# Performance work log

Measured on AMD Instinct MI355X. Metric: run time of the kernel, lower is better.

Reference implementation:

```python
import jax, jax.numpy as jnp
from jax import lax
import numpy as np

D_MODEL = 1024
BATCH = 32
SEQ = 256
DEPTH = 4
DEC_BATCH = 8
DEC_SEQ = 2048
PAST_LEN = 256

GRID_W = 64
HEAD_DIM = 64
CONV_CH = D_MODEL // 4
CONV_K = 31
ATTN_W = (D_MODEL - CONV_CH) // 2
GQA_HEADS = ATTN_W // HEAD_DIM
GQA_KV_HEADS = GQA_HEADS // 3
GQA_GROUP = GQA_HEADS // GQA_KV_HEADS
NA_HEADS = ATTN_W // HEAD_DIM
D_FF = 4 * D_MODEL
NA_WIN_R = 8
NA_WIN_C = 16
NA_CB = 16
NA_KC = NA_CB + NA_WIN_C
Q_BLOCK = 128
ROPE_THETA = 10000.0
EPS = 1e-6
NEG_INF = -1e30


def _rms(x, g):
    xf = x.astype(jnp.float32)
    y = xf * lax.rsqrt(jnp.mean(xf * xf, axis=-1, keepdims=True) + EPS)
    return (y * g.astype(jnp.float32)).astype(x.dtype)


def _layer_norm(x, g, b):
    xf = x.astype(jnp.float32)
    mu = jnp.mean(xf, axis=-1, keepdims=True)
    var = jnp.mean(jnp.square(xf - mu), axis=-1, keepdims=True)
    y = (xf - mu) * lax.rsqrt(var + EPS)
    return (y * g.astype(jnp.float32) + b.astype(jnp.float32)).astype(x.dtype)


def _modulation(cvec, w, b):
    m = (jax.nn.silu(cvec) @ w + b)[:, None, :]
    return jnp.split(m, 6, axis=-1)


def _axial_rope(x):
    n = x.shape[1]
    t = jnp.arange(n)
    positions = ((t // GRID_W).astype(jnp.float32), (t % GRID_W).astype(jnp.float32))
    half = HEAD_DIM // 2
    quarter = half // 2
    inv = 1.0 / (ROPE_THETA ** (jnp.arange(quarter, dtype=jnp.float32) * 2.0 / half))
    xf = x.astype(jnp.float32)
    parts = []
    for axis_i, p in enumerate(positions):
        seg = xf[..., axis_i * half:(axis_i + 1) * half]
        ang = p[:, None] * inv[None, :]
        cos = jnp.cos(ang)[None, :, None, :]
        sin = jnp.sin(ang)[None, :, None, :]
        s1, s2 = seg[..., :quarter], seg[..., quarter:]
        parts.append(s1 * cos - s2 * sin)
        parts.append(s2 * cos + s1 * sin)
    return jnp.concatenate(parts, axis=-1).astype(x.dtype)


def _blocked_attention(q, k, v):
    B, Lq, Hkv, G, Dh = q.shape
    nb = Lq // Q_BLOCK
    qb = jnp.moveaxis(q.reshape(B, nb, Q_BLOCK, Hkv, G, Dh), 1, 0)
    scale = Dh ** -0.5

    def one(qblk):
        s = jnp.einsum('bqhgd,bkhd->bhgqk', qblk, k, preferred_element_type=jnp.float32) * scale
        p = jax.nn.softmax(s, axis=-1).astype(v.dtype)
        return jnp.einsum('bhgqk,bkhd->bqhgd', p, v)

    out = lax.map(one, qb)
    return jnp.moveaxis(out, 0, 1).reshape(B, Lq, Hkv * G * Dh)


def _neighborhood_attention(q, k, v, kc, vc, rpb):
    B, S, H, Dh = q.shape
    rows = S // GRID_W
    wr = min(NA_WIN_R, rows)
    ncb = GRID_W // NA_CB
    qg = q.reshape(B, rows, ncb, NA_CB, H, Dh)
    kg = k.reshape(B, rows, GRID_W, H, Dh)
    vg = v.reshape(B, rows, GRID_W, H, Dh)
    m = np.arange(ncb)
    qcols = m[:, None] * NA_CB + np.arange(NA_CB)[None, :]
    kb = np.clip(m * NA_CB - NA_WIN_C // 2, 0, GRID_W - NA_KC)
    kcols = kb[:, None] + np.arange(NA_KC)[None, :]
    cs = np.clip(qcols - NA_WIN_C // 2, 0, GRID_W - NA_WIN_C)
    col_mask = (kcols[:, None, :] >= cs[..., None]) & (kcols[:, None, :] < cs[..., None] + NA_WIN_C)
    col_off = np.clip(kcols[:, None, :] - qcols[..., None] + NA_WIN_C - 1, 0, 2 * NA_WIN_C - 2)
    col_bias = rpb.astype(jnp.float32)[:, :, col_off]
    scale = Dh ** -0.5

    def one_row(r):
        rs = jnp.clip(r - wr // 2, 0, rows - wr)
        kr = lax.dynamic_slice_in_dim(kg, rs, wr, axis=1)[:, :, kcols]
        vr = lax.dynamic_slice_in_dim(vg, rs, wr, axis=1)[:, :, kcols]
        qr = lax.dynamic_index_in_dim(qg, r, axis=1, keepdims=False)
        row_off = rs + jnp.arange(wr) - r + NA_WIN_R - 1
        bias = jnp.take(col_bias, row_off, axis=1).transpose(0, 2, 3, 1, 4)
        s_loc = jnp.einsum('bmqhd,bamkhd->bhmqak', qr, kr, preferred_element_type=jnp.float32) * scale + bias[None]
        s_loc = jnp.where(col_mask[None, None, :, :, None, :], s_loc, NEG_INF)
        s_loc = s_loc.reshape(B, H, ncb, NA_CB, wr * NA_KC)
        s_ctx = jnp.einsum('bmqhd,bkhd->bhmqk', qr, kc, preferred_element_type=jnp.float32) * scale
        p = jax.nn.softmax(jnp.concatenate([s_loc, s_ctx], axis=-1), axis=-1).astype(v.dtype)
        p_loc = p[..., :wr * NA_KC].reshape(B, H, ncb, NA_CB, wr, NA_KC)
        p_ctx = p[..., wr * NA_KC:]
        return (jnp.einsum('bhmqak,bamkhd->bmqhd', p_loc, vr)
                + jnp.einsum('bhmqk,bkhd->bmqhd', p_ctx, vc))

    out = lax.map(one_row, jnp.arange(rows))
    return jnp.moveaxis(out, 0, 1).reshape(B, S, H * Dh)


def _conv_module(u, dw_w, dw_b, ln_g, ln_b):
    a, g = jnp.split(u, 2, axis=-1)
    h = a * jax.nn.sigmoid(g)
    h = lax.conv_general_dilated(h, dw_w[:, None, :], window_strides=(1,),
                                 padding=[(CONV_K // 2, CONV_K // 2)],
                                 dimension_numbers=('NWC', 'WIO', 'NWC'),
                                 feature_group_count=CONV_CH) + dw_b
    return jax.nn.silu(_layer_norm(h, ln_g, ln_b))


def _layer(x, mod, lw, ctx):
    (n1, n2, w_in, dw_w, dw_b, ln_g, ln_b, aqg, akg, nqg, nkg, rpb, w_out, w1, w2) = lw
    sh1, sc1, g1, sh2, sc2, g2 = mod
    B, L, _ = x.shape
    h = _rms(x, n1) * (1 + sc1) + sh1
    sizes = [2 * CONV_CH, GQA_HEADS * HEAD_DIM, GQA_KV_HEADS * HEAD_DIM, GQA_KV_HEADS * HEAD_DIM,
             NA_HEADS * HEAD_DIM, NA_HEADS * HEAD_DIM, NA_HEADS * HEAD_DIM]
    idx = [int(s) for s in np.cumsum(sizes)[:-1]]
    u_conv, qa, ka, va, qn, kn, vn = jnp.split(h @ w_in, idx, axis=-1)
    a_out = _conv_module(u_conv, dw_w, dw_b, ln_g, ln_b)
    qa = _rms(qa.reshape(B, L, GQA_HEADS, HEAD_DIM), aqg)
    ka = _rms(ka.reshape(B, L, GQA_KV_HEADS, HEAD_DIM), akg)
    va = va.reshape(B, L, GQA_KV_HEADS, HEAD_DIM)
    qn = _rms(qn.reshape(B, L, NA_HEADS, HEAD_DIM), nqg)
    kn = _rms(kn.reshape(B, L, NA_HEADS, HEAD_DIM), nkg)
    vn = vn.reshape(B, L, NA_HEADS, HEAD_DIM)
    if ctx is None:
        b_out = _blocked_attention(qa.reshape(B, L, GQA_KV_HEADS, GQA_GROUP, HEAD_DIM), ka, va)
        c_out = _blocked_attention(qn[:, :, :, None, :], kn, vn)
        new_ctx = (ka, va, kn, vn)
    else:
        ck_a, cv_a, ck_n, cv_n = ctx
        qa = _axial_rope(qa)
        ka = _axial_rope(ka)
        b_out = _blocked_attention(qa.reshape(B, L, GQA_KV_HEADS, GQA_GROUP, HEAD_DIM),
                                   jnp.concatenate([ka, ck_a], axis=1),
                                   jnp.concatenate([va, cv_a], axis=1))
        c_out = _neighborhood_attention(qn, kn, vn, ck_n, cv_n, rpb)
        new_ctx = None
    x = x + g1 * (jnp.concatenate([a_out, b_out, c_out], axis=-1) @ w_out)
    h = _rms(x, n2) * (1 + sc2) + sh2
    x = x + g2 * (jnp.square(jax.nn.relu(h @ w1)) @ w2)
    return x, new_ctx


def setup_inputs(seed: int = 0) -> dict:
    key = jax.random.key(seed)
    ks = jax.random.split(key, 32)
    f32 = jnp.float32
    nrm = lambda k, shape, s: jax.random.normal(k, shape, f32) * s
    D = D_MODEL
    in_w = 2 * CONV_CH + (GQA_HEADS + 2 * GQA_KV_HEADS) * HEAD_DIM + 3 * NA_HEADS * HEAD_DIM
    return {
        'x_prompt': nrm(ks[0], (BATCH, SEQ, D), 1.0),
        'x_sample': nrm(ks[1], (DEC_BATCH, DEC_SEQ, D), 1.0),
        'cache_attn_k': nrm(ks[2], (DEC_BATCH, DEPTH, PAST_LEN, GQA_KV_HEADS, HEAD_DIM), 1.0),
        'cache_attn_v': nrm(ks[3], (DEC_BATCH, DEPTH, PAST_LEN, GQA_KV_HEADS, HEAD_DIM), 1.0),
        'cache_na_k': nrm(ks[4], (DEC_BATCH, DEPTH, PAST_LEN, NA_HEADS, HEAD_DIM), 1.0),
        'cache_na_v': nrm(ks[5], (DEC_BATCH, DEPTH, PAST_LEN, NA_HEADS, HEAD_DIM), 1.0),
        'c': nrm(ks[6], (DEC_BATCH, D), 1.0),
        'c_ctx': nrm(ks[7], (D,), 1.0),
        'ada_w': nrm(ks[8], (DEPTH, D, 6 * D), 0.5 * D ** -0.5),
        'ada_b': nrm(ks[9], (DEPTH, 6 * D), 0.02),
        'norm1_g': 1.0 + nrm(ks[10], (DEPTH, D), 0.05),
        'norm2_g': 1.0 + nrm(ks[11], (DEPTH, D), 0.05),
        'w_in': nrm(ks[12], (DEPTH, D, in_w), D ** -0.5),
        'conv_dw_w': nrm(ks[13], (DEPTH, CONV_K, CONV_CH), CONV_K ** -0.5),
        'conv_dw_b': nrm(ks[14], (DEPTH, CONV_CH), 0.02),
        'conv_ln_g': 1.0 + nrm(ks[15], (DEPTH, CONV_CH), 0.05),
        'conv_ln_b': nrm(ks[16], (DEPTH, CONV_CH), 0.02),
        'attn_q_g': 1.0 + nrm(ks[17], (DEPTH, HEAD_DIM), 0.05),
        'attn_k_g': 1.0 + nrm(ks[18], (DEPTH, HEAD_DIM), 0.05),
        'na_q_g': 1.0 + nrm(ks[19], (DEPTH, HEAD_DIM), 0.05),
        'na_k_g': 1.0 + nrm(ks[20], (DEPTH, HEAD_DIM), 0.05),
        'na_rpb': nrm(ks[21], (DEPTH, NA_HEADS, 2 * NA_WIN_R - 1, 2 * NA_WIN_C - 1), 0.5),
        'w_out': nrm(ks[22], (DEPTH, D, D), D ** -0.5),
        'mlp_w1': nrm(ks[23], (DEPTH, D, D_FF), D ** -0.5),
        'mlp_w2': nrm(ks[24], (DEPTH, D_FF, D), D_FF ** -0.5),
    }


def reference(x_prompt, x_sample, cache_attn_k, cache_attn_v, cache_na_k, cache_na_v, c, c_ctx,
              ada_w, ada_b, norm1_g, norm2_g, w_in, conv_dw_w, conv_dw_b, conv_ln_g, conv_ln_b,
              attn_q_g, attn_k_g, na_q_g, na_k_g, na_rpb, w_out, mlp_w1, mlp_w2):
    xp = x_prompt
    xs = x_sample
    ak, av, nk, nv = [], [], [], []
    for l in range(DEPTH):
        lw = (norm1_g[l], norm2_g[l], w_in[l], conv_dw_w[l], conv_dw_b[l], conv_ln_g[l], conv_ln_b[l],
              attn_q_g[l], attn_k_g[l], na_q_g[l], na_k_g[l], na_rpb[l], w_out[l], mlp_w1[l], mlp_w2[l])
        mod_ctx = _modulation(c_ctx[None, :], ada_w[l], ada_b[l])
        xp, (k_a, v_a, k_n, v_n) = _layer(xp, mod_ctx, lw, None)
        ak.append(k_a)
        av.append(v_a)
        nk.append(k_n)
        nv.append(v_n)
        mod_lat = _modulation(c, ada_w[l], ada_b[l])
        ctx = (cache_attn_k[:, l], cache_attn_v[:, l], cache_na_k[:, l], cache_na_v[:, l])
        xs, _ = _layer(xs, mod_lat, lw, ctx)
    new_attn_k = jnp.stack(ak, axis=1)
    new_attn_v = jnp.stack(av, axis=1)
    new_na_k = jnp.stack(nk, axis=1)
    new_na_v = jnp.stack(nv, axis=1)
    return (xp, xs, new_attn_k, new_attn_v, new_na_k, new_na_v)
```

## Files before the change

### kernel.hip

```cpp
#include <hip/hip_runtime.h>
#include <hip/hip_cooperative_groups.h>
#include <cstdio>
#include <cstdint>
namespace cg = cooperative_groups;
namespace pg8 {
#define PG8_LAS __attribute__((address_space(3)))
typedef unsigned short bf16_t;
typedef short bf16x8 __attribute__((ext_vector_type(8)));
typedef float f32x4 __attribute__((ext_vector_type(4)));
typedef unsigned u32x4 __attribute__((ext_vector_type(4)));
constexpr int BM = 256, BK = 64, HALF = 128, HTB = HALF * BK * 2  , STAGE_BYTES = 8 * HTB, NXCD = 8, WGM = 8;

__host__ __device__ __forceinline__ int lds_byte(int r, int c) { const int st = (r >> 4) * 2 + (c >> 5), rr = r & 15, cc = c & 31, ob = rr * 64 + cc * 2; return st * 1024 + (ob ^ (((ob >> 9) & 1) << 5)); }
__host__ __device__ __forceinline__ void stage_rc(int b, int& R, int& C) { const int st = b / 1024, sb = b % 1024, swz = sb ^ (((sb >> 9) & 1) << 5); R = (st >> 1) * 16 + swz / 64; C = (st & 1) * 32 + (swz % 64) / 2; }
__host__ __device__ __forceinline__ int perm32(int rho) { const int n = rho >> 4, i = rho & 15; return 8 * (i >> 2) + 4 * n + (i & 3); }

struct Unit { int pm, pn; };
struct Gemm { const bf16_t* A; const bf16_t* Bt; int M, N, K; };

struct StaticOrder {
    int nM, nN, nwg, G, c;
    __host__ __device__ void init(int M, int N, int G_, int c_) { nM = M / BM; nN = N / BM; nwg = nM * nN; G = G_; c = c_; }
    __host__ __device__ bool next(int i, Unit& u) const {
        const long L = (long)i * G + c; if (L >= nwg) return false;
// ... 287 lines not shown
#pragma unroll
    for (int j = 0; j < NMOD; ++j) scr[(wave * NMOD + j) * 64 + lane] = acc[j];
    __syncthreads();
    for (int idx = tid; idx < NMOD * 64; idx += 512) {
        const int j = idx >> 6, ln = idx & 63; float s = 0.f;
#pragma unroll
        for (int w = 0; w < 8; ++w) s += scr[(w * NMOD + j) * 64 + ln];
        if (badd) s += badd[n0 + ln];
        out[(size_t)j * ostride + n0 + ln] = s;
    }
    __syncthreads();
}

DI void conv_unit(int ct, int l, const bf16_t* RAW, bf16_t* ATT, const float* dw_w, const float* dw_b, const float* ln_g, const float* ln_b, float* lds, int tid) {
    const int row0 = ct * 64;
    int seq0, L;
    if (row0 < MP) { seq0 = row0 & ~255; L = 256; } else { seq0 = MP + ((row0 - MP) & ~2047); L = 2048; }
    const int t0 = row0 - seq0;
    for (int it = tid; it < 94 * 32; it += 512) {
        const int rr = it >> 5, c8 = it & 31, t = t0 - 15 + rr;
        float hv[8];
        if (t >= 0 && t < L) {
            const bf16_t* p = RAW + (size_t)(seq0 + t) * INW + c8 * 8;
            const u32x4 wa = *(const u32x4*)p, wg = *(const u32x4*)(p + 256);
            float a[8], g[8]; unpack8(wa, a); unpack8(wg, g);
#pragma unroll
            for (int e = 0; e < 8; ++e) hv[e] = a[e] * sigmoidf_(g[e]);
        } else {
#pragma unroll
            for (int e = 0; e < 8; ++e) hv[e] = 0.f;
        }
        float* d = lds + rr * 256 + c8 * 8;
        *(f32x4*)d = (f32x4){hv[0], hv[1], hv[2], hv[3]}; *(f32x4*)(d + 4) = (f32x4){hv[4], hv[5], hv[6], hv[7]};
    }
    __syncthreads();
    const int c = tid & 255, th = tid >> 8;
    float w[31];
#pragma unroll
    for (int k = 0; k < 31; ++k) w[k] = dw_w[(size_t)(l * 31 + k) * 256 + c];
    const float bias = dw_b[l * 256 + c];
    float outv[32];
#pragma unroll
    for (int ch = 0; ch < 2; ++ch) {
        float hv[46];
#pragma unroll
        for (int i = 0; i < 46; ++i) hv[i] = lds[(th * 32 + ch * 16 + i) * 256 + c];
#pragma unroll
        for (int o = 0; o < 16; ++o) {
            float s = bias;
#pragma unroll
            for (int k = 0; k < 31; ++k) s += hv[o + k] * w[k];
            outv[ch * 16 + o] = s;
        }
    }
    __syncthreads();
#pragma unroll
    for (int o = 0; o < 32; ++o) lds[(th * 32 + o) * 256 + c] = outv[o];
    __syncthreads();
    const int wave = tid >> 6, lane = tid & 63;
    const f32x4 g4 = *(const f32x4*)(ln_g + l * 256 + 4 * lane), b4 = *(const f32x4*)(ln_b + l * 256 + 4 * lane);
#pragma unroll
    for (int i = 0; i < 8; ++i) {
        const int tk = wave * 8 + i;
        const f32x4 v = *(const f32x4*)(lds + tk * 256 + 4 * lane);
        const float mean = wave_sum((v.x + v.y) + (v.z + v.w)) * (1.f / 256.f);
        const f32x4 dv = v - mean;
        const float var = wave_sum((dv.x * dv.x + dv.y * dv.y) + (dv.z * dv.z + dv.w * dv.w)) * (1.f / 256.f);
        const float rstd = rsqrtf(var + EPS);
        f32x4 y = dv * rstd * g4 + b4;
        y.x *= sigmoidf_(y.x); y.y *= sigmoidf_(y.y); y.z *= sigmoidf_(y.z); y.w *= sigmoidf_(y.w);
        u32x2 o; o.x = pk2(y.x, y.y); o.y = pk2(y.z, y.w);
        *(u32x2*)(ATT + (size_t)(row0 + tk) * D + 4 * lane) = o;
    }
    __syncthreads();
}

struct PrepP { const bf16_t* RAW; bf16_t* Q; bf16_t* K; bf16_t* VT; float* out; const float *aqg, *akg, *nqg, *nkg; };
DI void qkv_unit(int ct, int l, const PrepP& P, bf16_t* ldsv, int tid) {
    const int row0 = ct * 64;
    const bool prompt = row0 < MP;
    int seq0, L, sb;
    if (prompt) { seq0 = row0 & ~255; L = 256; sb = row0 >> 8; } else { seq0 = MP + ((row0 - MP) & ~2047); L = 2048; sb = (row0 - MP) >> 11; }
    const int t0 = row0 - seq0;
    for (int it = tid; it < 64 * 20 * 8; it += 512) {
        const int c8 = it & 7, hr = it >> 3, tok = hr / 20, hd = hr - tok * 20;
        const int row = row0 + tok, t = t0 + tok;
        int rcol; const float* gw; bool isq;
        if (hd < 6) { rcol = 512 + 64 * hd; gw = P.aqg; isq = true; }
        else if (hd < 8) { rcol = 896 + 64 * (hd - 6); gw = P.akg; isq = false; }
        else if (hd < 14) { rcol = 1152 + 64 * (hd - 8); gw = P.nqg; isq = true; }
        else { rcol = 1536 + 64 * (hd - 14); gw = P.nkg; isq = false; }
        const u32x4 wv = *(const u32x4*)(P.RAW + (size_t)row * INW + rcol + 8 * c8);
        float v[8]; unpack8(wv, v);
        float ss = 0.f;
#pragma unroll
        for (int e = 0; e < 8; ++e) ss += v[e] * v[e];
        ss += __shfl_xor(ss, 1); ss += __shfl_xor(ss, 2); ss += __shfl_xor(ss, 4);
        const float rstd = rsqrtf(ss * (1.f / 64.f) + EPS);
        const f32x4 g0 = *(const f32x4*)(gw + l * 64 + 8 * c8), g1 = *(const f32x4*)(gw + l * 64 + 8 * c8 + 4);
        v[0] *= rstd * g0.x; v[1] *= rstd * g0.y; v[2] *= rstd * g0.z; v[3] *= rstd * g0.w;
        v[4] *= rstd * g1.x; v[5] *= rstd * g1.y; v[6] *= rstd * g1.z; v[7] *= rstd * g1.w;
        const bool rope = (!prompt) && (hd < 8);
        const float pos = (float)((c8 >> 2) ? (t & 63) : (t >> 6));
        const bool first = (c8 & 2) == 0;
#pragma unroll
        for (int e = 0; e < 8; ++e) {
            const float pv = __shfl_xor(v[e], 2);
            const int jj = 8 * (c8 & 1) + e;
            const float inv = exp2f(-(float)jj * 0.8304820237218406f);
            const float ang = pos * inv;
            float sn, cs; __sincosf(ang, &sn, &cs);
            const float r = first ? (v[e] * cs - pv * sn) : (v[e] * cs + pv * sn);
            v[e] = rope ? r : v[e];
        }
        if (isq) {
            const int qcol = (hd < 6) ? 64 * hd : 384 + 64 * (hd - 8);
            u32x4 o; o.x = pk2(v[0] * QSCALE, v[1] * QSCALE); o.y = pk2(v[2] * QSCALE, v[3] * QSCALE); o.z = pk2(v[4] * QSCALE, v[5] * QSCALE); o.w = pk2(v[6] * QSCALE, v[7] * QSCALE);
            *(u32x4*)(P.Q + (size_t)row * 768 + qcol + 8 * c8) = o;
        } else {
            const int kcol = (hd < 8) ? 64 * (hd - 6) : 128 + 64 * (hd - 14);
            u32x4 o; o.x = pk2(v[0], v[1]); o.y = pk2(v[2], v[3]); o.z = pk2(v[4], v[5]); o.w = pk2(v[6], v[7]);
            *(u32x4*)(P.K + (size_t)row * 512 + kcol + 8 * c8) = o;
            if (prompt) {
                float* op;
                if (hd < 8) op = P.out + OFF_AK + ((((size_t)sb * 4 + l) * 256 + t) * 2 + (hd - 6)) * 64 + 8 * c8;
                else        op = P.out + OFF_NK + ((((size_t)sb * 4 + l) * 256 + t) * 6 + (hd - 14)) * 64 + 8 * c8;
                *(f32x4*)op = (f32x4){v[0], v[1], v[2], v[3]}; *(f32x4*)(op + 4) = (f32x4){v[4], v[5], v[6], v[7]};
            }
        }
    }
    for (int it = tid; it < 64 * 64; it += 512) {
        const int tok = it >> 6, ch = it & 63;
        const int cc = ch * 8, rcol = (cc < 128) ? 1024 + cc : 1920 + (cc - 128);
        const u32x4 wv = *(const u32x4*)(P.RAW + (size_t)(row0 + tok) * INW + rcol);
        *(u32x4*)(ldsv + tok * 512 + cc) = wv;
        if (prompt) {
            float v[8]; unpack8(wv, v);
            const int t = t0 + tok; float* op;
            if (cc < 128) op = P.out + OFF_AV + (((size_t)sb * 4 + l) * 256 + t) * 128 + cc;
            else          op = P.out + OFF_NV + (((size_t)sb * 4 + l) * 256 + t) * 384 + (cc - 128);
            *(f32x4*)op = (f32x4){v[0], v[1], v[2], v[3]}; *(f32x4*)(op + 4) = (f32x4){v[4], v[5], v[6], v[7]};
        }
    }
    __syncthreads();
    for (int it = tid; it < 512 * 8; it += 512) {
        const int hd_d = it & 511, g = it >> 9;
        unsigned short e[8];
#pragma unroll
        for (int jj = 0; jj < 8; ++jj) { const int p = 8 * g + jj; const int key = (p & ~31) + permkey(p & 31); e[jj] = ldsv[key * 512 + hd_d]; }
        u32x4 o; o.x = e[0] | ((unsigned)e[1] << 16); o.y = e[2] | ((unsigned)e[3] << 16); o.z = e[4] | ((unsigned)e[5] << 16); o.w = e[6] | ((unsigned)e[7] << 16);
        const size_t base = prompt ? ((size_t)sb * 512 + hd_d) * 256 : (size_t)MP * 512 + ((size_t)sb * 512 + hd_d) * 2048;
        *(u32x4*)(P.VT + base + t0 + 8 * g) = o;
    }
    __syncthreads();
}

struct Seg { const bf16_t* k; int kp; const bf16_t* v; int vp; int nt; };
#define MFMA32(a, b, c) __builtin_amdgcn_mfma_f32_32x32x16_bf16((a), (b), (c), 0, 0, 0)
DI void ld_k(const Seg& A, const Seg& B, int t, int r32, int hi, bf16x8 (&kf)[4]) {
    const bf16_t* kp; int kpi;
    if (t < A.nt) { kp = A.k + (size_t)(32 * t) * A.kp; kpi = A.kp; }
    else { const int tb = t - A.nt; kp = B.k + (size_t)(32 * tb) * B.kp; kpi = B.kp; }
#pragma unroll
    for (int kk = 0; kk < 4; ++kk) kf[kk] = *(const bf16x8*)(kp + (size_t)r32 * kpi + 16 * kk + 8 * hi);
}
DI void ld_v(const Seg& A, const Seg& B, int t, int r32, int hi, bf16x8 (&vf)[2][2]) {
    const bf16_t* vp; int vpi;
    if (t < A.nt) { vp = A.v + 32 * t; vpi = A.vp; }
    else { const int tb = t - A.nt; vp = B.v + 32 * tb; vpi = B.vp; }
#pragma unroll
    for (int db = 0; db < 2; ++db)
#pragma unroll
        for (int s = 0; s < 2; ++s) vf[db][s] = *(const bf16x8*)(vp + (size_t)(32 * db + r32) * vpi + 16 * s + 8 * hi);
}
template <bool NA> DI void attn_wave(const bf16_t* Qp, const Seg A, const Seg B, bf16_t* Op, const float* rpbh, int r, int rs, int lane_) {
    int lane = lane_; asm volatile("" : "+v"(lane));
    const int r32 = lane & 31, hi = lane >> 5;
    bf16x8 qf[2][4];
#pragma unroll
    for (int qb = 0; qb < 2; ++qb)
#pragma unroll
        for (int kk = 0; kk < 4; ++kk) qf[qb][kk] = *(const bf16x8*)(Qp + (size_t)(32 * qb + r32) * 768 + 16 * kk + 8 * hi);
    f32x16 o[2][2];
#pragma unroll
    for (int a = 0; a < 2; ++a)
#pragma unroll
        for (int b = 0; b < 2; ++b)
#pragma unroll
            for (int i = 0; i < 16; ++i) o[a][b][i] = 0.f;
    float mrun[2] = {-1e30f, -1e30f}, lrun[2] = {0.f, 0.f};
    const int nt = A.nt + B.nt;
    bf16x8 kf[4], vf[2][2], kn[4];
    ld_k(A, B, 0, r32, hi, kf);
    for (int t = 0; t < nt; ++t) {
        const int tn = (t + 1 < nt) ? t + 1 : t;
        ld_v(A, B, t, r32, hi, vf);
        ld_k(A, B, tn, r32, hi, kn);
#pragma unroll
        for (int qb = 0; qb < 2; ++qb) {
            f32x16 s;
#pragma unroll
            for (int i = 0; i < 16; ++i) s[i] = 0.f;
#pragma unroll
            for (int kk = 0; kk < 4; ++kk) s = MFMA32(kf[kk], qf[qb][kk], s);
            if (NA) {
                if (t < A.nt) {
                    const int a = t >> 1, half = t & 1;
                    const float* bp = rpbh + (rs + a - r + 7) * 31;
                    const int qc = 32 * qb + r32; const int cs = min(max(qc - 8, 0), 48);
#pragma unroll
                    for (int i = 0; i < 16; ++i) {
                        const int kc = 32 * half + crow(i, hi);
                        const bool valid = (kc >= cs) && (kc < cs + 16);
                        const int co = min(max(kc - qc + 15, 0), 30);
                        const float bia = bp[co] * LOG2E;
                        s[i] = valid ? s[i] + bia : -1e30f;
                    }
                }
            }
            float mx = s[0];
#pragma unroll
            for (int i = 1; i < 16; ++i) mx = fmaxf(mx, s[i]);
            mx = fmaxf(mx, __shfl_xor(mx, 32));
            const float mn = fmaxf(mrun[qb], mx);
            const float alpha = __builtin_amdgcn_exp2f(mrun[qb] - mn);
            mrun[qb] = mn;
            float ps = 0.f;
#pragma unroll
            for (int i = 0; i < 16; ++i) { const float p = __builtin_amdgcn_exp2f(s[i] - mn); s[i] = p; ps += p; }
            lrun[qb] = lrun[qb] * alpha + ps;
#pragma unroll
            for (int i = 0; i < 16; ++i) { o[qb][0][i] *= alpha; o[qb][1][i] *= alpha; }
            u32x4 p0, p1;
            p0.x = pk2(s[0], s[1]); p0.y = pk2(s[2], s[3]); p0.z = pk2(s[4], s[5]); p0.w = pk2(s[6], s[7]);
            p1.x = pk2(s[8], s[9]); p1.y = pk2(s[10], s[11]); p1.z = pk2(s[12], s[13]); p1.w = pk2(s[14], s[15]);
            const bf16x8 P0 = __builtin_bit_cast(bf16x8, p0), P1 = __builtin_bit_cast(bf16x8, p1);
#pragma unroll
            for (int db = 0; db < 2; ++db) { o[qb][db] = MFMA32(vf[db][0], P0, o[qb][db]); o[qb][db] = MFMA32(vf[db][1], P1, o[qb][db]); }
        }
#pragma unroll
        for (int kk = 0; kk < 4; ++kk) kf[kk] = kn[kk];
    }
#pragma unroll
    for (int qb = 0; qb < 2; ++qb) {
        const float lt = lrun[qb] + __shfl_xor(lrun[qb], 32);
        const float inv = 1.f / lt;
        bf16_t* orow = Op + (size_t)(32 * qb + r32) * D;
#pragma unroll
        for (int db = 0; db < 2; ++db)
#pragma unroll
            for (int g = 0; g < 4; ++g) {
                u32x2 w; w.x = pk2(o[qb][db][4 * g] * inv, o[qb][db][4 * g + 1] * inv); w.y = pk2(o[qb][db][4 * g + 2] * inv, o[qb][db][4 * g + 3] * inv);
                *(u32x2*)(orow + 32 * db + 8 * g + 4 * hi) = w;
            }
    }
}

struct AttnP { const bf16_t *Q, *K, *VT, *KCA, *VCA, *KCN, *VCN; bf16_t* ATT; const float* rpb; };
DI void attn_run_unit(int uid, int l, const AttnP& P, int lane) {
    const Seg none{nullptr, 0, nullptr, 0, 0};
    if (uid < 1536) {
        const int qc = uid & 31, bh = uid >> 5, b = bh / 6, h = bh - 6 * b, kvh = h / 3;
        const int row0 = MP + b * 2048;
        Seg A{P.K + (size_t)row0 * 512 + kvh * 64, 512, P.VT + (size_t)MP * 512 + ((size_t)b * 512 + kvh * 64) * 2048, 2048, 64};
        Seg B{P.KCA + ((size_t)((b * 4 + l) * 2 + kvh) * 256) * 64, 64, P.VCA + ((size_t)((b * 4 + l) * 2 + kvh) * 64) * 256, 256, 8};
        attn_wave<false>(P.Q + (size_t)(row0 + qc * 64) * 768 + h * 64, A, B, P.ATT + (size_t)(row0 + qc * 64) * D + 256 + h * 64, nullptr, 0, 0, lane);
    } else if (uid < 3072) {
        const int u = uid - 1536, r = u & 31, bh = u >> 5, b = bh / 6, h = bh - 6 * b;
        const int row0 = MP + b * 2048, rs = min(max(r - 4, 0), 24);
        Seg A{P.K + (size_t)(row0 + rs * 64) * 512 + 128 + h * 64, 512, P.VT + (size_t)MP * 512 + ((size_t)b * 512 + 128 + h * 64) * 2048 + rs * 64, 2048, 16};
        Seg B{P.KCN + ((size_t)((b * 4 + l) * 6 + h) * 256) * 64, 64, P.VCN + ((size_t)((b * 4 + l) * 6 + h) * 64) * 256, 256, 8};
        attn_wave<true>(P.Q + (size_t)(row0 + r * 64) * 768 + 384 + h * 64, A, B, P.ATT + (size_t)(row0 + r * 64) * D + 640 + h * 64, P.rpb + (size_t)(l * 6 + h) * 15 * 31, r, rs, lane);
    } else if (uid < 3840) {
        const int u = uid - 3072, qc = u & 3, bh = u >> 2, b = bh / 6, h = bh - 6 * b, kvh = h / 3;
        const int row0 = b * 256;
        Seg A{P.K + (size_t)row0 * 512 + kvh * 64, 512, P.VT + ((size_t)b * 512 + kvh * 64) * 256, 256, 8};
        attn_wave<false>(P.Q + (size_t)(row0 + qc * 64) * 768 + h * 64, A, none, P.ATT + (size_t)(row0 + qc * 64) * D + 256 + h * 64, nullptr, 0, 0, lane);
    } else {
        const int u = uid - 3840, qc = u & 3, bh = u >> 2, b = bh / 6, h = bh - 6 * b;
        const int row0 = b * 256;
        Seg A{P.K + (size_t)row0 * 512 + 128 + h * 64, 512, P.VT + ((size_t)b * 512 + 128 + h * 64) * 256, 256, 8};
        attn_wave<false>(P.Q + (size_t)(row0 + qc * 64) * 768 + 384 + h * 64, A, none, P.ATT + (size_t)(row0 + qc * 64) * D + 640 + h * 64, nullptr, 0, 0, lane);
    }
}

struct Args {
    const float* in[25]; float* out; unsigned char* ws; int ph_lo, ph_hi;
};
#define XB_TMO      128
#define XB_XCNT(j)  (256  + 64 * (j))
#define XB_XSUB(j)  (1280 + 64 * (j))
#define XB_XGEN(j)  (2304 + 64 * (j))
#define XB_TOP      3328
#define XB_TOPGEN   3392
#define XCD_BAR_WORDS 3456
#define XB_SPIN_CAP (1u << 18)

__device__ __forceinline__ unsigned xb_ld(unsigned* p)              { return __hip_atomic_load(p, __ATOMIC_RELAXED, __HIP_MEMORY_SCOPE_AGENT); }
__device__ __forceinline__ unsigned xb_add(unsigned* p, unsigned v) { return __hip_atomic_fetch_add(p, v, __ATOMIC_RELAXED, __HIP_MEMORY_SCOPE_AGENT); }
__device__ __forceinline__ unsigned xb_xcc_id() { return (unsigned)__builtin_amdgcn_s_getreg((3 << 11) | 20) & 0xFu; }
#define XB_SPIN(cond, bar) do { unsigned _sp = 0; while (cond) { __builtin_amdgcn_s_sleep(1); \
    if ((++_sp & 255u) == 0u) { if (xb_ld(&(bar)[XB_TMO])) break; if (_sp > XB_SPIN_CAP) { atomicAdd(&(bar)[XB_TMO], 1u); break; } } } } while (0)

struct XcdBarrier {
    unsigned* bar; unsigned x;
    volatile LAS unsigned* st;
};

__device__ __forceinline__ XcdBarrier xcd_barrier_post(unsigned* bar, volatile LAS unsigned* st) {
    XcdBarrier b; b.bar = bar; b.x = xb_xcc_id(); b.st = st;
    if (threadIdx.x == 0) (void)xb_add(&bar[XB_XCNT(b.x)], 1u);
    return b;
}
__device__ __forceinline__ void xcd_barrier_complete(unsigned* bar, unsigned x, unsigned& nloc, unsigned& nx) {
    const unsigned G = gridDim.x * gridDim.y * gridDim.z;
    unsigned sum, cnt, mine, sp = 0u;
    for (;;) {
        sum = 0u; cnt = 0u; mine = 0u;
#pragma unroll
        for (unsigned j = 0; j < 16; ++j) { const unsigned c = xb_ld(&bar[XB_XCNT(j)]); sum += c; cnt += (c > 0u) ? 1u : 0u; mine = (j == x) ? c : mine; }
        if (sum == G) break;
        __builtin_amdgcn_s_sleep(1);
        if ((++sp & 255u) == 0u) { if (xb_ld(&bar[XB_TMO])) break; if (sp > XB_SPIN_CAP) { atomicAdd(&bar[XB_TMO], 1u); break; } }
    }
    nloc = mine > 0u ? mine : 1u; nx = cnt > 0u ? cnt : 1u;
}

__device__ __forceinline__ void xcd_barrier(const XcdBarrier& b) {
    asm volatile("s_waitcnt vmcnt(0)" ::: "memory");
    __syncthreads();
    if (threadIdx.x == 0) {
        unsigned* bar = b.bar;
        __builtin_amdgcn_s_waitcnt(0);
        unsigned nloc = b.st[0], nx = b.st[1];
        if (nloc == 0u) { xcd_barrier_complete(bar, b.x, nloc, nx); b.st[0] = nloc; b.st[1] = nx; }
        const unsigned old = xb_add(&bar[XB_XSUB(b.x)], 1u);
        const unsigned gen = old / nloc;
        if (old + 1u == (gen + 1u) * nloc) {
            __builtin_amdgcn_fence(__ATOMIC_RELEASE, "agent");
            asm volatile("s_waitcnt vmcnt(0)" ::: "memory");
            const unsigned og = xb_add(&bar[XB_TOP], 1u);
            const unsigned tg = og / nx;
            if (og + 1u == (tg + 1u) * nx) xb_add(&bar[XB_TOPGEN], 1u);
            else XB_SPIN(xb_ld(&bar[XB_TOPGEN]) == tg, bar);
            __builtin_amdgcn_fence(__ATOMIC_ACQUIRE, "agent");
            xb_add(&bar[XB_XGEN(b.x)], 1u);
            asm volatile("s_waitcnt vmcnt(0)" ::: "memory");
        } else {
            XB_SPIN(xb_ld(&bar[XB_XGEN(b.x)]) == gen, bar);
            __builtin_amdgcn_fence(__ATOMIC_ACQUIRE, "agent");
            asm volatile("s_waitcnt vmcnt(0)" ::: "memory");
        }
    }
    __syncthreads();
}

typedef const __attribute__((address_space(4))) char* kargp_t;
DI const float* ldin(int i) { kargp_t kp = (kargp_t)__builtin_amdgcn_kernarg_segment_ptr(); asm volatile("" : "+s"(kp)); return (const float*)(*(const __attribute__((address_space(4))) unsigned long long*)(kp + 8 * i)); }
DI float* ldout() { return (float*)ldin(25); }
DI unsigned char* ldws() { return (unsigned char*)ldin(26); }
DI int opq_tid() { int t = threadIdx.x; asm volatile("" : "+v"(t)); return t; }

__global__ void __launch_bounds__(512, 2) fwd_kernel(Args a) {
    extern __shared__ __attribute__((aligned(16))) unsigned char lds[];
    cg::grid_group grid = cg::this_grid();
    const int G = gridDim.x, bx = blockIdx.x, NGW = G * 8;
    const int lo = a.ph_lo, hi = a.ph_hi;
#define IN(k) (lo <= (k) && (k) < hi)
    volatile LAS unsigned* MISC = (volatile LAS unsigned*)((LAS unsigned char*)lds + 131072);
    if (threadIdx.x < 16) MISC[threadIdx.x] = 0u;
    __syncthreads();
    XcdBarrier xbar; xbar.bar = (unsigned*)ldws(); xbar.x = 0; xbar.st = nullptr;
    if (hi - lo > 1) xbar = xcd_barrier_post((unsigned*)ldws(), MISC + 8);
    if (hi < 0) grid.sync();
#define SEAM(k) do { if (IN(k) && (k) + 1 < hi) xcd_barrier(xbar); } while (0)
#define WSP(T, off) ((T*)(ws + (off)))

    for (int sx_ = 0; sx_ < SYNCX; ++sx_) xcd_barrier(xbar);
    if (IN(0)) for (int rep_ = 0; rep_ < REP_P; ++rep_) {
        if (rep_) xcd_barrier(xbar);
        const int tid = opq_tid(), lane = tid & 63, wave = __builtin_amdgcn_readfirstlane(tid >> 6), gw = bx * 8 + wave;
        unsigned char* ws = ldws();
        {
            const float *cvec = ldin(6), *c_ctx = ldin(7), *ada_w = ldin(8), *ada_b = ldin(9);
            float* mod = WSP(float, WS_MOD);
            for (int u = bx; u < DEPTH * 96; u += G) {
                const int l = u / 96, nb = u - l * 96;
                gemv9_unit(ada_w + (size_t)l * D * 6144, 6144, nb * 64, c_ctx, cvec, D, true, ada_b + l * 6144, mod + (size_t)l * NMOD * 6144, 6144, (float*)lds, tid);
            }
        }
        {
            const float *w_in = ldin(12), *w_out = ldin(22), *w1 = ldin(23), *w2 = ldin(24);
            bf16_t *WIN = WSP(bf16_t, WS_WIN), *WOUT = WSP(bf16_t, WS_WOUT), *W1T = WSP(bf16_t, WS_W1), *W2T = WSP(bf16_t, WS_W2);
            LAS float* scr = (LAS float*)((LAS unsigned char*)lds + wave * 16384);
            constexpr int I_IN = 16 * 72, I_OUT = 16 * 32, I_1 = 16 * 128, I_2 = 64 * 32, I_L = I_IN + I_OUT + I_1 + I_2;
            for (int it = gw; it < DEPTH * I_L; it += NGW) {
                const int l = it / I_L; int r = it - l * I_L;
                if (r < I_IN) { transpose_item(w_in + (size_t)l * D * INW, D, INW, WIN + (size_t)l * INW * D, scr, r, lane); continue; } r -= I_IN;
                if (r < I_OUT) { transpose_item(w_out + (size_t)l * D * D, D, D, WOUT + (size_t)l * D * D, scr, r, lane); continue; } r -= I_OUT;
                if (r < I_1) { transpose_item(w1 + (size_t)l * D * FF, D, FF, W1T + (size_t)l * FF * D, scr, r, lane); continue; } r -= I_1;
                transpose_item(w2 + (size_t)l * FF * D, FF, D, W2T + (size_t)l * D * FF, scr, r, lane);
            }
        }
        {
            const float *cache_ak = ldin(2), *cache_av = ldin(3), *cache_nk = ldin(4), *cache_nv = ldin(5);
            bf16_t *KCA = WSP(bf16_t, WS_KCA), *VCA = WSP(bf16_t, WS_VCA), *KCN = WSP(bf16_t, WS_KCN), *VCN = WSP(bf16_t, WS_VCN);
            const int gt = bx * 512 + tid, NGT = G * 512;
            for (int e = gt; e < 8 * 4 * 256 * 8 * 8; e += NGT) {
                const int c8 = e & 7, hh = (e >> 3) & 7, key = (e >> 6) & 255, bl = e >> 14;
                const float* src; bf16_t* dst;
                if (hh < 2) { src = cache_ak + (((size_t)bl * 256 + key) * 2 + hh) * 64 + 8 * c8; dst = KCA + (((size_t)bl * 2 + hh) * 256 + key) * 64 + 8 * c8; }
                else { src = cache_nk + (((size_t)bl * 256 + key) * 6 + (hh - 2)) * 64 + 8 * c8; dst = KCN + (((size_t)bl * 6 + (hh - 2)) * 256 + key) * 64 + 8 * c8; }
                const f32x4 v0 = *(const f32x4*)src, v1 = *(const f32x4*)(src + 4);
                u32x4 o; o.x = pk2(v0.x, v0.y); o.y = pk2(v0.z, v0.w); o.z = pk2(v1.x, v1.y); o.w = pk2(v1.z, v1.w);
                *(u32x4*)dst = o;
            }
            for (int e = gt; e < 8 * 4 * 8 * 32 * 64; e += NGT) {
                const int d = e & 63, g = (e >> 6) & 31, hh = (e >> 11) & 7, bl = e >> 14;
                unsigned short q[8];
#pragma unroll
                for (int jj = 0; jj < 8; ++jj) {
                    const int p = 8 * g + jj, key = (p & ~31) + permkey(p & 31);
                    const float v = (hh < 2) ? cache_av[(((size_t)bl * 256 + key) * 2 + hh) * 64 + d] : cache_nv[(((size_t)bl * 256 + key) * 6 + (hh - 2)) * 64 + d];
                    q[jj] = (unsigned short)(pk2(v, 0.f) & 0xffffu);
                }
                u32x4 o; o.x = q[0] | ((unsigned)q[1] << 16); o.y = q[2] | ((unsigned)q[3] << 16); o.z = q[4] | ((unsigned)q[5] << 16); o.w = q[6] | ((unsigned)q[7] << 16);
                bf16_t* dst = (hh < 2) ? VCA + (((size_t)bl * 2 + hh) * 64 + d) * 256 + 8 * g : VCN + (((size_t)bl * 6 + (hh - 2)) * 64 + d) * 256 + 8 * g;
                *(u32x4*)dst = o;
            }
        }
    }
    SEAM(0);
    if (IN(1)) for (int rep_ = 0; rep_ < REP_P; ++rep_) {
        if (rep_) xcd_barrier(xbar);
        const int tid = opq_tid(), lane = tid & 63, wave = __builtin_amdgcn_readfirstlane(tid >> 6), gw = bx * 8 + wave;
        unsigned char* ws = ldws();
        float* mod = WSP(float, WS_MOD);
        {
            const float *w_in = ldin(12), *w1 = ldin(23);
            float *bias1 = WSP(float, WS_BIAS1), *bias2 = WSP(float, WS_BIAS2);
            for (int u = bx; u < DEPTH * 100; u += G) {
                const int l = u / 100; int r = u - l * 100;
                const float* ml = mod + (size_t)l * NMOD * 6144;
                if (r < 36) gemv9_unit(w_in + (size_t)l * D * INW, INW, r * 64, ml, ml + 6144, 6144, false, nullptr, bias1 + (size_t)l * NMOD * INW, INW, (float*)lds, tid);
                else { r -= 36; gemv9_unit(w1 + (size_t)l * D * FF, FF, r * 64, ml + 3072, ml + 6144 + 3072, 6144, false, nullptr, bias2 + (size_t)l * NMOD * FF, FF, (float*)lds, tid); }
            }
        }
        {
            const float *x_prompt = ldin(0), *x_sample = ldin(1), *norm1_g = ldin(10);
            bf16_t* XG = WSP(bf16_t, WS_XG); float* ssq = WSP(float, WS_SSQ);
            for (int row = gw; row < M; row += NGW) {
                const float* xr = (row < MP) ? x_prompt + (size_t)row * D : x_sample + (size_t)(row - MP) * D;
                const float* scp = mod + (size_t)modidx(row) * 6144 + 1024;
                float s = 0.f;
#pragma unroll
                for (int j = 0; j < 4; ++j) {
                    const int c = 256 * j + 4 * lane;
                    const f32x4 v = *(const f32x4*)(xr + c);
                    s += (v.x * v.x + v.y * v.y) + (v.z * v.z + v.w * v.w);
                    const f32x4 y = v * (*(const f32x4*)(norm1_g + c)) * (*(const f32x4*)(scp + c) + 1.0f);
                    u32x2 w; w.x = pk2(y.x, y.y); w.y = pk2(y.z, y.w);
                    *(u32x2*)(XG + (size_t)row * D + c) = w;
                }
                s = wave_sum(s);
                if (lane < 16) ssq[(size_t)row * 16 + lane] = (lane == 0) ? s : 0.f;
            }
        }
    }
    SEAM(1);
#pragma nounroll
    for (int l_ = 0; l_ < DEPTH; ++l_) {
        int l = l_; asm volatile("" : "+s"(l));
        const int p0 = 2 + 6 * l;
        if (IN(p0)) for (int rep_ = 0; rep_ < REP_G1; ++rep_) {
            unsigned char* ws = ldws();
            pg8::Gemm g{WSP(bf16_t, WS_XG), WSP(bf16_t, WS_WIN) + (size_t)l * INW * D, M, INW, D}; pg8::StaticOrder S; S.init(M, INW, G, bx);
            EpiLin<0> E{WSP(bf16_t, WS_RAW), INW, WSP(float, WS_BIAS1) + (size_t)l * NMOD * INW, INW, WSP(float, WS_SSQ)};
            pg8::gemm_phase<EpiLin<0>, pg8::StaticOrder, true, true>((LAS unsigned char*)lds, g, S, E);
        }
        SEAM(p0);
        if (IN(p0 + 1)) for (int rep_ = 0; rep_ < REP_PREP; ++rep_) {
            const int tid = opq_tid();
            unsigned char* ws = ldws();
            for (int u = bx; u < 768; u += G) {
                if (u < 384) conv_unit(u, l, WSP(bf16_t, WS_RAW), WSP(bf16_t, WS_ATT), ldin(13), ldin(14), ldin(15), ldin(16), (float*)lds, tid);
                else { PrepP P{WSP(bf16_t, WS_RAW), WSP(bf16_t, WS_Q), WSP(bf16_t, WS_K), WSP(bf16_t, WS_VT), ldout(), ldin(17), ldin(18), ldin(19), ldin(20)}; qkv_unit(u - 384, l, P, (bf16_t*)lds, tid); }
            }
        }
        SEAM(p0 + 1);
        if (IN(p0 + 2)) for (int rep_ = 0; rep_ < REP_ATTN; ++rep_) {
            const int tid = opq_tid(), lane = tid & 63, wave = __builtin_amdgcn_readfirstlane(tid >> 6), gw = bx * 8 + wave;
            unsigned char* ws = ldws();
            AttnP P{WSP(bf16_t, WS_Q), WSP(bf16_t, WS_K), WSP(bf16_t, WS_VT), WSP(bf16_t, WS_KCA), WSP(bf16_t, WS_VCA), WSP(bf16_t, WS_KCN), WSP(bf16_t, WS_VCN), WSP(bf16_t, WS_ATT), ldin(21)};
            const bool bal = (NGW == 2048);
            const int nu = bal ? (gw < 1536 ? 2 : 3) : (4608 - gw + NGW - 1) / NGW;
            for (int k = 0; k < nu; ++k) {
                const int uid = bal ? (gw < 1536 ? (k == 0 ? gw : 3072 + gw) : 1536 + 3 * (gw - 1536) + k) : gw + k * NGW;
                attn_run_unit(uid, l, P, lane);
            }
        }
        SEAM(p0 + 2);
        if (IN(p0 + 3)) {
            unsigned char* ws = ldws(); float* X = ldout();
            const float* ml = WSP(float, WS_MOD) + (size_t)l * NMOD * 6144;
            pg8::Gemm g{WSP(bf16_t, WS_ATT), WSP(bf16_t, WS_WOUT) + (size_t)l * D * D, M, D, D}; pg8::StaticOrder S; S.init(M, D, G, bx);
            EpiRes E{l == 0 ? ldin(0) : X, l == 0 ? ldin(1) : X + (size_t)MP * D, X, ml + 2048, ldin(11) + l * D, ml + 4096, WSP(bf16_t, WS_XG), WSP(float, WS_SSQ), 1};
            pg8::gemm_phase<EpiRes, pg8::StaticOrder, true, true>((LAS unsigned char*)lds, g, S, E);
            SEAM(p0 + 3);
        }
        if (IN(p0 + 4)) for (int rep_ = 0; rep_ < REP_G3; ++rep_) {
// ... 51 lines not shown
```

Measured before the change: 4.940 ms.

## Store Q/K/V and cached KV in MFMA fragment-tiled layout for attention

Q, K, V^T and the converted context caches are now written in per-head 32-key tiles of 2048 elements, ordered so each lane's MFMA fragment is one contiguous 16-byte load at lane*8. The attention loaders become simple strided loads with no row pitch, replacing scattered row-major gathers. The QK-norm/rope producer is also reorganised so each thread handles half a head row (32 values), which removes the cross-lane shuffles in rope. In exchange the producer's global writes are more scattered, and it uses more registers per thread.

```diff
diff --git a/kernel.hip b/kernel.hip
--- a/kernel.hip
+++ b/kernel.hip
@@ -393,52 +393,66 @@
     int seq0, L, sb;
     if (prompt) { seq0 = row0 & ~255; L = 256; sb = row0 >> 8; } else { seq0 = MP + ((row0 - MP) & ~2047); L = 2048; sb = (row0 - MP) >> 11; }
     const int t0 = row0 - seq0;
-    for (int it = tid; it < 64 * 20 * 8; it += 512) {
-        const int c8 = it & 7, hr = it >> 3, tok = hr / 20, hd = hr - tok * 20;
+    {
+    const int lane = tid & 63, wave = __builtin_amdgcn_readfirstlane(tid >> 6), half = lane >> 5;
+    for (int wi = wave; wi < 40; wi += 8) {
+        const int hd = wi >> 1, tok = (wi & 1) * 32 + (lane & 31);
         const int row = row0 + tok, t = t0 + tok;
         int rcol; const float* gw; bool isq;
         if (hd < 6) { rcol = 512 + 64 * hd; gw = P.aqg; isq = true; }
         else if (hd < 8) { rcol = 896 + 64 * (hd - 6); gw = P.akg; isq = false; }
         else if (hd < 14) { rcol = 1152 + 64 * (hd - 8); gw = P.nqg; isq = true; }
         else { rcol = 1536 + 64 * (hd - 14); gw = P.nkg; isq = false; }
-        const u32x4 wv = *(const u32x4*)(P.RAW + (size_t)row * INW + rcol + 8 * c8);
-        float v[8]; unpack8(wv, v);
+        float v[32];
+        const bf16_t* rp = P.RAW + (size_t)row * INW + rcol + 32 * half;
+#pragma unroll
+        for (int c = 0; c < 4; ++c) { const u32x4 wv = *(const u32x4*)(rp + 8 * c); float tmp[8]; unpack8(wv, tmp);
+#pragma unroll
+            for (int e2 = 0; e2 < 8; ++e2) v[8 * c + e2] = tmp[e2]; }
         float ss = 0.f;
 #pragma unroll
-        for (int e = 0; e < 8; ++e) ss += v[e] * v[e];
-        ss += __shfl_xor(ss, 1); ss += __shfl_xor(ss, 2); ss += __shfl_xor(ss, 4);
+        for (int d = 0; d < 32; ++d) ss += v[d] * v[d];
+        ss += __shfl_xor(ss, 32);
         const float rstd = rsqrtf(ss * (1.f / 64.f) + EPS);
-        const f32x4 g0 = *(const f32x4*)(gw + l * 64 + 8 * c8), g1 = *(const f32x4*)(gw + l * 64 + 8 * c8 + 4);
-        v[0] *= rstd * g0.x; v[1] *= rstd * g0.y; v[2] *= rstd * g0.z; v[3] *= rstd * g0.w;
-        v[4] *= rstd * g1.x; v[5] *= rstd * g1.y; v[6] *= rstd * g1.z; v[7] *= rstd * g1.w;
-        const bool rope = (!prompt) && (hd < 8);
-        const float pos = (float)((c8 >> 2) ? (t & 63) : (t >> 6));
-        const bool first = (c8 & 2) == 0;
-#pragma unroll
-        for (int e = 0; e < 8; ++e) {
-            const float pv = __shfl_xor(v[e], 2);
-            const int jj = 8 * (c8 & 1) + e;
-            const float inv = exp2f(-(float)jj * 0.8304820237218406f);
-            const float ang = pos * inv;
-            float sn, cs; __sincosf(ang, &sn, &cs);
-            const float r = first ? (v[e] * cs - pv * sn) : (v[e] * cs + pv * sn);
-            v[e] = rope ? r : v[e];
+        const float* gp = gw + l * 64 + 32 * half;
+#pragma unroll
+        for (int c4 = 0; c4 < 8; ++c4) { const f32x4 g4 = *(const f32x4*)(gp + 4 * c4); v[4 * c4] *= rstd * g4.x; v[4 * c4 + 1] *= rstd * g4.y; v[4 * c4 + 2] *= rstd * g4.z; v[4 * c4 + 3] *= rstd * g4.w; }
+        if ((!prompt) && (hd < 8)) {
+            const float pos = (float)(half ? (t & 63) : (t >> 6));
+#pragma unroll
+            for (int j = 0; j < 16; ++j) {
+                const float inv = exp2f(-(float)j * 0.8304820237218406f);
+                float sn, cs; __sincosf(pos * inv, &sn, &cs);
+                const float a = v[j], b = v[16 + j];
+                v[j] = a * cs - b * sn; v[16 + j] = b * cs + a * sn;
+            }
         }
         if (isq) {
-            const int qcol = (hd < 6) ? 64 * hd : 384 + 64 * (hd - 8);
-            u32x4 o; o.x = pk2(v[0] * QSCALE, v[1] * QSCALE); o.y = pk2(v[2] * QSCALE, v[3] * QSCALE); o.z = pk2(v[4] * QSCALE, v[5] * QSCALE); o.w = pk2(v[6] * QSCALE, v[7] * QSCALE);
-            *(u32x4*)(P.Q + (size_t)row * 768 + qcol + 8 * c8) = o;
+            const int qh = (hd < 6) ? hd : 6 + (hd - 8);
+            bf16_t* qp = P.Q + (prompt ? ((size_t)(sb * 12 + qh) * 8 + (t >> 5)) * 2048 : (size_t)MP * 768 + ((size_t)(sb * 12 + qh) * 64 + (t >> 5)) * 2048) + (t & 31) * 8 + half * 1024;
+#pragma unroll
+            for (int c = 0; c < 4; ++c) {
+                u32x4 o; o.x = pk2(v[8 * c] * QSCALE, v[8 * c + 1] * QSCALE); o.y = pk2(v[8 * c + 2] * QSCALE, v[8 * c + 3] * QSCALE);
+                o.z = pk2(v[8 * c + 4] * QSCALE, v[8 * c + 5] * QSCALE); o.w = pk2(v[8 * c + 6] * QSCALE, v[8 * c + 7] * QSCALE);
+                *(u32x4*)(qp + c * 256) = o;
+            }
         } else {
-            const int kcol = (hd < 8) ? 64 * (hd - 6) : 128 + 64 * (hd - 14);
-            u32x4 o; o.x = pk2(v[0], v[1]); o.y = pk2(v[2], v[3]); o.z = pk2(v[4], v[5]); o.w = pk2(v[6], v[7]);
-            *(u32x4*)(P.K + (size_t)row * 512 + kcol + 8 * c8) = o;
+            const int kh = (hd < 8) ? (hd - 6) : 2 + (hd - 14);
+            bf16_t* kp = P.K + (prompt ? ((size_t)(sb * 8 + kh) * 8 + (t >> 5)) * 2048 : (size_t)MP * 512 + ((size_t)(sb * 8 + kh) * 64 + (t >> 5)) * 2048) + (t & 31) * 8 + half * 1024;
+#pragma unroll
+            for (int c = 0; c < 4; ++c) {
+                u32x4 o; o.x = pk2(v[8 * c], v[8 * c + 1]); o.y = pk2(v[8 * c + 2], v[8 * c + 3]); o.z = pk2(v[8 * c + 4], v[8 * c + 5]); o.w = pk2(v[8 * c + 6], v[8 * c + 7]);
+                *(u32x4*)(kp + c * 256) = o;
+            }
             if (prompt) {
                 float* op;
-                if (hd < 8) op = P.out + OFF_AK + ((((size_t)sb * 4 + l) * 256 + t) * 2 + (hd - 6)) * 64 + 8 * c8;
-                else        op = P.out + OFF_NK + ((((size_t)sb * 4 + l) * 256 + t) * 6 + (hd - 14)) * 64 + 8 * c8;
-                *(f32x4*)op = (f32x4){v[0], v[1], v[2], v[3]}; *(f32x4*)(op + 4) = (f32x4){v[4], v[5], v[6], v[7]};
-            }
-        }
+                if (hd < 8) op = P.out + OFF_AK + ((((size_t)sb * 4 + l) * 256 + t) * 2 + (hd - 6)) * 64 + 32 * half;
+                else        op = P.out + OFF_NK + ((((size_t)sb * 4 + l) * 256 + t) * 6 + (hd - 14)) * 64 + 32 * half;
+#pragma unroll
+                for (int c4 = 0; c4 < 8; ++c4) *(f32x4*)(op + 4 * c4) = (f32x4){v[4 * c4], v[4 * c4 + 1], v[4 * c4 + 2], v[4 * c4 + 3]};
+            }
+        }
+    }
     }
     for (int it = tid; it < 64 * 64; it += 512) {
         const int tok = it >> 6, ch = it & 63;
@@ -460,29 +474,26 @@
 #pragma unroll
         for (int jj = 0; jj < 8; ++jj) { const int p = 8 * g + jj; const int key = (p & ~31) + permkey(p & 31); e[jj] = ldsv[key * 512 + hd_d]; }
         u32x4 o; o.x = e[0] | ((unsigned)e[1] << 16); o.y = e[2] | ((unsigned)e[3] << 16); o.z = e[4] | ((unsigned)e[5] << 16); o.w = e[6] | ((unsigned)e[7] << 16);
-        const size_t base = prompt ? ((size_t)sb * 512 + hd_d) * 256 : (size_t)MP * 512 + ((size_t)sb * 512 + hd_d) * 2048;
-        *(u32x4*)(P.VT + base + t0 + 8 * g) = o;
-    }
-    __syncthreads();
-}
-
-struct Seg { const bf16_t* k; int kp; const bf16_t* v; int vp; int nt; };
+        const int vh = hd_d >> 6, dd = hd_d & 63, tile = (t0 >> 5) + (g >> 2);
+        const size_t base = prompt ? ((size_t)(sb * 8 + vh) * 8 + tile) * 2048 : (size_t)MP * 512 + ((size_t)(sb * 8 + vh) * 64 + tile) * 2048;
+        *(u32x4*)(P.VT + base + ((((dd >> 5) * 2 + ((g >> 1) & 1)) * 2 + (g & 1)) * 32 + (dd & 31)) * 8) = o;
+    }
+    __syncthreads();
+}
+
+struct Seg { const bf16_t* k; const bf16_t* v; int nt; };
 #define MFMA32(a, b, c) __builtin_amdgcn_mfma_f32_32x32x16_bf16((a), (b), (c), 0, 0, 0)
-DI void ld_k(const Seg& A, const Seg& B, int t, int r32, int hi, bf16x8 (&kf)[4]) {
-    const bf16_t* kp; int kpi;
-    if (t < A.nt) { kp = A.k + (size_t)(32 * t) * A.kp; kpi = A.kp; }
-    else { const int tb = t - A.nt; kp = B.k + (size_t)(32 * tb) * B.kp; kpi = B.kp; }
-#pragma unroll
-    for (int kk = 0; kk < 4; ++kk) kf[kk] = *(const bf16x8*)(kp + (size_t)r32 * kpi + 16 * kk + 8 * hi);
-}
-DI void ld_v(const Seg& A, const Seg& B, int t, int r32, int hi, bf16x8 (&vf)[2][2]) {
-    const bf16_t* vp; int vpi;
-    if (t < A.nt) { vp = A.v + 32 * t; vpi = A.vp; }
-    else { const int tb = t - A.nt; vp = B.v + 32 * tb; vpi = B.vp; }
+DI void ld_k(const Seg& A, const Seg& B, int t, int lane, bf16x8 (&kf)[4]) {
+    const bf16_t* kp = (t < A.nt) ? A.k + (size_t)t * 2048 : B.k + (size_t)(t - A.nt) * 2048;
+#pragma unroll
+    for (int kk = 0; kk < 4; ++kk) kf[kk] = *(const bf16x8*)(kp + kk * 512 + lane * 8);
+}
+DI void ld_v(const Seg& A, const Seg& B, int t, int lane, bf16x8 (&vf)[2][2]) {
+    const bf16_t* vp = (t < A.nt) ? A.v + (size_t)t * 2048 : B.v + (size_t)(t - A.nt) * 2048;
 #pragma unroll
     for (int db = 0; db < 2; ++db)
 #pragma unroll
-        for (int s = 0; s < 2; ++s) vf[db][s] = *(const bf16x8*)(vp + (size_t)(32 * db + r32) * vpi + 16 * s + 8 * hi);
+        for (int s = 0; s < 2; ++s) vf[db][s] = *(const bf16x8*)(vp + (db * 2 + s) * 512 + lane * 8);
 }
 template <bool NA> DI void attn_wave(const bf16_t* Qp, const Seg A, const Seg B, bf16_t* Op, const float* rpbh, int r, int rs, int lane_) {
     int lane = lane_; asm volatile("" : "+v"(lane));
@@ -491,7 +502,7 @@
 #pragma unroll
     for (int qb = 0; qb < 2; ++qb)
 #pragma unroll
-        for (int kk = 0; kk < 4; ++kk) qf[qb][kk] = *(const bf16x8*)(Qp + (size_t)(32 * qb + r32) * 768 + 16 * kk + 8 * hi);
+        for (int kk = 0; kk < 4; ++kk) qf[qb][kk] = *(const bf16x8*)(Qp + qb * 2048 + kk * 512 + lane * 8);
     f32x16 o[2][2];
 #pragma unroll
     for (int a = 0; a < 2; ++a)
@@ -502,11 +513,11 @@
     float mrun[2] = {-1e30f, -1e30f}, lrun[2] = {0.f, 0.f};
     const int nt = A.nt + B.nt;
     bf16x8 kf[4], vf[2][2], kn[4];
-    ld_k(A, B, 0, r32, hi, kf);
+    ld_k(A, B, 0, lane, kf);
     for (int t = 0; t < nt; ++t) {
         const int tn = (t + 1 < nt) ? t + 1 : t;
-        ld_v(A, B, t, r32, hi, vf);
-        ld_k(A, B, tn, r32, hi, kn);
+        ld_v(A, B, t, lane, vf);
+        ld_k(A, B, tn, lane, kn);
 #pragma unroll
         for (int qb = 0; qb < 2; ++qb) {
             f32x16 s;
@@ -569,29 +580,30 @@
 
 struct AttnP { const bf16_t *Q, *K, *VT, *KCA, *VCA, *KCN, *VCN; bf16_t* ATT; const float* rpb; };
 DI void attn_run_unit(int uid, int l, const AttnP& P, int lane) {
-    const Seg none{nullptr, 0, nullptr, 0, 0};
+    const Seg none{nullptr, nullptr, 0};
+    const size_t QS = (size_t)MP * 768, KS = (size_t)MP * 512;
     if (uid < 1536) {
         const int qc = uid & 31, bh = uid >> 5, b = bh / 6, h = bh - 6 * b, kvh = h / 3;
         const int row0 = MP + b * 2048;
-        Seg A{P.K + (size_t)row0 * 512 + kvh * 64, 512, P.VT + (size_t)MP * 512 + ((size_t)b * 512 + kvh * 64) * 2048, 2048, 64};
-        Seg B{P.KCA + ((size_t)((b * 4 + l) * 2 + kvh) * 256) * 64, 64, P.VCA + ((size_t)((b * 4 + l) * 2 + kvh) * 64) * 256, 256, 8};
-        attn_wave<false>(P.Q + (size_t)(row0 + qc * 64) * 768 + h * 64, A, B, P.ATT + (size_t)(row0 + qc * 64) * D + 256 + h * 64, nullptr, 0, 0, lane);
+        Seg A{P.K + KS + (size_t)(b * 8 + kvh) * 64 * 2048, P.VT + KS + (size_t)(b * 8 + kvh) * 64 * 2048, 64};
+        Seg B{P.KCA + (size_t)((b * 4 + l) * 2 + kvh) * 16384, P.VCA + (size_t)((b * 4 + l) * 2 + kvh) * 16384, 8};
+        attn_wave<false>(P.Q + QS + ((size_t)(b * 12 + h) * 64 + 2 * qc) * 2048, A, B, P.ATT + (size_t)(row0 + qc * 64) * D + 256 + h * 64, nullptr, 0, 0, lane);
     } else if (uid < 3072) {
         const int u = uid - 1536, r = u & 31, bh = u >> 5, b = bh / 6, h = bh - 6 * b;
         const int row0 = MP + b * 2048, rs = min(max(r - 4, 0), 24);
-        Seg A{P.K + (size_t)(row0 + rs * 64) * 512 + 128 + h * 64, 512, P.VT + (size_t)MP * 512 + ((size_t)b * 512 + 128 + h * 64) * 2048 + rs * 64, 2048, 16};
-        Seg B{P.KCN + ((size_t)((b * 4 + l) * 6 + h) * 256) * 64, 64, P.VCN + ((size_t)((b * 4 + l) * 6 + h) * 64) * 256, 256, 8};
-        attn_wave<true>(P.Q + (size_t)(row0 + r * 64) * 768 + 384 + h * 64, A, B, P.ATT + (size_t)(row0 + r * 64) * D + 640 + h * 64, P.rpb + (size_t)(l * 6 + h) * 15 * 31, r, rs, lane);
+        Seg A{P.K + KS + ((size_t)(b * 8 + 2 + h) * 64 + 2 * rs) * 2048, P.VT + KS + ((size_t)(b * 8 + 2 + h) * 64 + 2 * rs) * 2048, 16};
+        Seg B{P.KCN + (size_t)((b * 4 + l) * 6 + h) * 16384, P.VCN + (size_t)((b * 4 + l) * 6 + h) * 16384, 8};
+        attn_wave<true>(P.Q + QS + ((size_t)(b * 12 + 6 + h) * 64 + 2 * r) * 2048, A, B, P.ATT + (size_t)(row0 + r * 64) * D + 640 + h * 64, P.rpb + (size_t)(l * 6 + h) * 15 * 31, r, rs, lane);
     } else if (uid < 3840) {
         const int u = uid - 3072, qc = u & 3, bh = u >> 2, b = bh / 6, h = bh - 6 * b, kvh = h / 3;
         const int row0 = b * 256;
-        Seg A{P.K + (size_t)row0 * 512 + kvh * 64, 512, P.VT + ((size_t)b * 512 + kvh * 64) * 256, 256, 8};
-        attn_wave<false>(P.Q + (size_t)(row0 + qc * 64) * 768 + h * 64, A, none, P.ATT + (size_t)(row0 + qc * 64) * D + 256 + h * 64, nullptr, 0, 0, lane);
+        Seg A{P.K + (size_t)(b * 8 + kvh) * 8 * 2048, P.VT + (size_t)(b * 8 + kvh) * 8 * 2048, 8};
+        attn_wave<false>(P.Q + ((size_t)(b * 12 + h) * 8 + 2 * qc) * 2048, A, none, P.ATT + (size_t)(row0 + qc * 64) * D + 256 + h * 64, nullptr, 0, 0, lane);
     } else {
         const int u = uid - 3840, qc = u & 3, bh = u >> 2, b = bh / 6, h = bh - 6 * b;
         const int row0 = b * 256;
-        Seg A{P.K + (size_t)row0 * 512 + 128 + h * 64, 512, P.VT + ((size_t)b * 512 + 128 + h * 64) * 256, 256, 8};
-        attn_wave<false>(P.Q + (size_t)(row0 + qc * 64) * 768 + 384 + h * 64, A, none, P.ATT + (size_t)(row0 + qc * 64) * D + 640 + h * 64, nullptr, 0, 0, lane);
+        Seg A{P.K + (size_t)(b * 8 + 2 + h) * 8 * 2048, P.VT + (size_t)(b * 8 + 2 + h) * 8 * 2048, 8};
+        attn_wave<false>(P.Q + ((size_t)(b * 12 + 6 + h) * 8 + 2 * qc) * 2048, A, none, P.ATT + (size_t)(row0 + qc * 64) * D + 640 + h * 64, nullptr, 0, 0, lane);
     }
 }
 
@@ -720,8 +732,8 @@
             for (int e = gt; e < 8 * 4 * 256 * 8 * 8; e += NGT) {
                 const int c8 = e & 7, hh = (e >> 3) & 7, key = (e >> 6) & 255, bl = e >> 14;
                 const float* src; bf16_t* dst;
-                if (hh < 2) { src = cache_ak + (((size_t)bl * 256 + key) * 2 + hh) * 64 + 8 * c8; dst = KCA + (((size_t)bl * 2 + hh) * 256 + key) * 64 + 8 * c8; }
-                else { src = cache_nk + (((size_t)bl * 256 + key) * 6 + (hh - 2)) * 64 + 8 * c8; dst = KCN + (((size_t)bl * 6 + (hh - 2)) * 256 + key) * 64 + 8 * c8; }
+                if (hh < 2) { src = cache_ak + (((size_t)bl * 256 + key) * 2 + hh) * 64 + 8 * c8; dst = KCA + (((size_t)bl * 2 + hh) * 8 + (key >> 5)) * 2048 + (c8 * 32 + (key & 31)) * 8; }
+                else { src = cache_nk + (((size_t)bl * 256 + key) * 6 + (hh - 2)) * 64 + 8 * c8; dst = KCN + (((size_t)bl * 6 + (hh - 2)) * 8 + (key >> 5)) * 2048 + (c8 * 32 + (key & 31)) * 8; }
                 const f32x4 v0 = *(const f32x4*)src, v1 = *(const f32x4*)(src + 4);
                 u32x4 o; o.x = pk2(v0.x, v0.y); o.y = pk2(v0.z, v0.w); o.z = pk2(v1.x, v1.y); o.w = pk2(v1.z, v1.w);
                 *(u32x4*)dst = o;
@@ -736,7 +748,8 @@
                     q[jj] = (unsigned short)(pk2(v, 0.f) & 0xffffu);
                 }
                 u32x4 o; o.x = q[0] | ((unsigned)q[1] << 16); o.y = q[2] | ((unsigned)q[3] << 16); o.z = q[4] | ((unsigned)q[5] << 16); o.w = q[6] | ((unsigned)q[7] << 16);
-                bf16_t* dst = (hh < 2) ? VCA + (((size_t)bl * 2 + hh) * 64 + d) * 256 + 8 * g : VCN + (((size_t)bl * 6 + (hh - 2)) * 64 + d) * 256 + 8 * g;
+                const int voff = (g >> 2) * 2048 + ((((d >> 5) * 2 + ((g >> 1) & 1)) * 2 + (g & 1)) * 32 + (d & 31)) * 8;
+                bf16_t* dst = (hh < 2) ? VCA + ((size_t)bl * 2 + hh) * 16384 + voff : VCN + ((size_t)bl * 6 + (hh - 2)) * 16384 + voff;
                 *(u32x4*)dst = o;
             }
         }
```

Result: faster. 4.624 ms (-6.4%).
